# Kernel tuning notes

Measured on AMD Instinct MI355X. Metric: run time of the kernel, lower is better.

The kernel has to match this reference:

```python
"""Hybrid bidirectional encoder trunk (Hymba-style parallel head groups).

Each layer: RMSNorm -> one combined input projection whose columns are split among
  A) chunked gMLP spatial gating (6 heads x 128 ch, 128-position chunks, full 128x128 W_s),
  B) FNet Fourier mixing (4 groups x 128 ch, Re of orthonormal 2-D DFT over (positions, group channels)),
  C) bidirectional S5 diagonal SSM (48 groups x 16 ch, 64 complex states per group, ZOH,
     associative scan each direction, Re(C h) + D u, then GELU + sigmoid GLU),
per-mixer output RMSNorm, concat -> one output projection -> residual; then RMSNorm -> SwiGLU FFN -> residual.
Final RMSNorm. Two request batches share all weights.
Inputs: x_prompt (BATCH, SEQ, D_MODEL), x_sample (DEC_BATCH, DEC_SEQ, D_MODEL).
Outputs: (y_prompt (BATCH, SEQ, D_MODEL), y_sample (DEC_BATCH, DEC_SEQ, D_MODEL)).
"""
import math
import jax, jax.numpy as jnp
from jax import lax

D_MODEL = 2048
BATCH = 4
SEQ = 4096
DEPTH = 2
DEC_BATCH = 2
DEC_SEQ = 4096

MIX_WIDTH = D_MODEL
A_HEADS = 6
A_HEAD_DIM = 128
A_WIDTH = A_HEADS * A_HEAD_DIM
CHUNK = 128
B_HEADS = 4
B_HEAD_DIM = 128
B_WIDTH = B_HEADS * B_HEAD_DIM
C_WIDTH = MIX_WIDTH - A_WIDTH - B_WIDTH
C_GROUP = 16
C_GROUPS = C_WIDTH // C_GROUP
C_STATE = 64
IN_WIDTH = 2 * A_WIDTH + B_WIDTH + C_WIDTH
D_FF = -(-8 * D_MODEL // (3 * 256)) * 256
EPS = 1e-6


def rms_norm(x, g):
    xf = x.astype(jnp.float32)
    y = xf * lax.rsqrt(jnp.mean(xf * xf, axis=-1, keepdims=True) + EPS)
    return (y * g.astype(jnp.float32)).astype(x.dtype)


def gmlp_mixer(z, v_gain, w_s, b_s):
    nb, s, _ = z.shape
    z = jax.nn.gelu(z)
    u, v = jnp.split(z, 2, axis=-1)
    v = rms_norm(v.reshape(nb, s, A_HEADS, A_HEAD_DIM), v_gain.reshape(A_HEADS, A_HEAD_DIM))
    vc = v.reshape(nb, s // CHUNK, CHUNK, A_HEADS, A_HEAD_DIM)
    mixed = jnp.einsum('hqk,bnkhd->bnqhd', w_s, vc) + b_s.T[None, None, :, :, None]
    return u * mixed.reshape(nb, s, A_WIDTH)


def fourier_mixer(z):
    nb, s, _ = z.shape
    zh = z.reshape(nb, s, B_HEADS, B_HEAD_DIM).astype(jnp.float32)
    f = jnp.fft.fft2(zh, axes=(1, 3), norm='ortho').real
    return f.reshape(nb, s, B_WIDTH).astype(z.dtype)


def _complex_diag_scan(a_re, a_im, x_re, x_im, reverse):
    def combine(e1, e2):
        a1r, a1i, x1r, x1i = e1
        a2r, a2i, x2r, x2i = e2
        return (a2r * a1r - a2i * a1i,
                a2r * a1i + a2i * a1r,
                a2r * x1r - a2i * x1i + x2r,
                a2r * x1i + a2i * x1r + x2i)
    ar = jnp.broadcast_to(a_re, x_re.shape)
    ai = jnp.broadcast_to(a_im, x_re.shape)
    _, _, hr, hi = lax.associative_scan(combine, (ar, ai, x_re, x_im), axis=1, reverse=reverse)
    return hr, hi


def s5_mixer(z, lam_re, lam_im, log_step, b_re, b_im, c_re, c_im, d_skip, w_glu, b_glu):
    nb, s, _ = z.shape
    f32 = jnp.float32
    u = z.reshape(nb, s, C_GROUPS, C_GROUP).astype(f32)
    lr = lam_re.astype(f32)
    li = lam_im.astype(f32)
    step = jnp.exp(log_step.astype(f32))[..., None]
    mag = jnp.exp(lr * step)
    ab_re = mag * jnp.cos(li * step)
    ab_im = mag * jnp.sin(li * step)
    den = lr * lr + li * li
    nr = ab_re - 1.0
    q_re = (nr * lr + ab_im * li) / den
    q_im = (ab_im * lr - nr * li) / den
    br = b_re.astype(f32)[None]
    bi = b_im.astype(f32)[None]
    bb_re = q_re[..., None] * br - q_im[..., None] * bi
    bb_im = q_re[..., None] * bi + q_im[..., None] * br
    h_re = 0.0
    h_im = 0.0
    for t, rev in ((0, False), (1, True)):
        xr = jnp.einsum('bsgc,gpc->bsgp', u, bb_re[t])
        xi = jnp.einsum('bsgc,gpc->bsgp', u, bb_im[t])
        hr, hi = _complex_diag_scan(ab_re[t], ab_im[t], xr, xi, rev)
        h_re = h_re + hr
        h_im = h_im + hi
    y = (jnp.einsum('bsgp,gcp->bsgc', h_re, c_re.astype(f32))
         - jnp.einsum('bsgp,gcp->bsgc', h_im, c_im.astype(f32))
         + d_skip.astype(f32).reshape(C_GROUPS, C_GROUP) * u)
    y = jax.nn.gelu(y.reshape(nb, s, C_WIDTH)).astype(z.dtype)
    return y * jax.nn.sigmoid(y @ w_glu + b_glu)


def trunk(x, p):
    for l in range(DEPTH):
        h = rms_norm(x, p['norm1_g'][l])
        zin = h @ p['w_in'][l]
        za = zin[..., :2 * A_WIDTH]
        zb = zin[..., 2 * A_WIDTH:2 * A_WIDTH + B_WIDTH]
        zc = zin[..., 2 * A_WIDTH + B_WIDTH:]
        ya = gmlp_mixer(za, p['a_v_g'][l], p['a_ws'][l], p['a_bs'][l])
        yb = fourier_mixer(zb)
        yc = s5_mixer(zc, p['c_lam_re'][l], p['c_lam_im'][l], p['c_log_step'][l],
                      p['c_b_re'][l], p['c_b_im'][l], p['c_c_re'][l], p['c_c_im'][l],
                      p['c_d'][l], p['c_w_glu'][l], p['c_b_glu'][l])
        og = p['out_norm_g'][l]
        y = jnp.concatenate([
            rms_norm(ya, og[:A_WIDTH]),
            rms_norm(yb, og[A_WIDTH:A_WIDTH + B_WIDTH]),
            rms_norm(yc, og[A_WIDTH + B_WIDTH:])], axis=-1)
        x = x + y @ p['w_out'][l]
        h = rms_norm(x, p['norm2_g'][l])
        x = x + (jax.nn.silu(h @ p['w_gate'][l]) * (h @ p['w_up'][l])) @ p['w_down'][l]
    return rms_norm(x, p['final_g'])


def setup_inputs(seed: int = 0) -> dict:
    key = jax.random.key(seed)
    k = jax.random.split(key, 24)
    f32 = jnp.float32
    nrm = lambda kk, shape, scale: jax.random.normal(kk, shape, f32) * scale
    n_idx = jnp.arange(C_STATE, dtype=f32)
    return {
        'x_prompt': nrm(k[0], (BATCH, SEQ, D_MODEL), 1.0),
        'x_sample': nrm(k[1], (DEC_BATCH, DEC_SEQ, D_MODEL), 1.0),
        'norm1_g': 1.0 + nrm(k[2], (DEPTH, D_MODEL), 0.02),
        'w_in': nrm(k[3], (DEPTH, D_MODEL, IN_WIDTH), D_MODEL ** -0.5),
        'a_v_g': 1.0 + nrm(k[4], (DEPTH, A_WIDTH), 0.02),
        'a_ws': nrm(k[5], (DEPTH, A_HEADS, CHUNK, CHUNK), 0.5 * CHUNK ** -0.5),
        'a_bs': 1.0 + nrm(k[6], (DEPTH, A_HEADS, CHUNK), 0.02),
        'c_lam_re': -0.5 + nrm(k[7], (DEPTH, 2, C_GROUPS, C_STATE), 0.01),
        'c_lam_im': math.pi * n_idx + nrm(k[8], (DEPTH, 2, C_GROUPS, C_STATE), 0.01),
        'c_log_step': jax.random.uniform(k[9], (DEPTH, 2, C_GROUPS), f32, math.log(1e-3), math.log(1e-1)),
        'c_b_re': nrm(k[10], (DEPTH, C_GROUPS, C_STATE, C_GROUP), (2 * C_GROUP) ** -0.5),
        'c_b_im': nrm(k[11], (DEPTH, C_GROUPS, C_STATE, C_GROUP), (2 * C_GROUP) ** -0.5),
        'c_c_re': nrm(k[12], (DEPTH, C_GROUPS, C_GROUP, C_STATE), C_STATE ** -0.5),
        'c_c_im': nrm(k[13], (DEPTH, C_GROUPS, C_GROUP, C_STATE), C_STATE ** -0.5),
        'c_d': nrm(k[14], (DEPTH, C_WIDTH), 1.0),
        'c_w_glu': nrm(k[15], (DEPTH, C_WIDTH, C_WIDTH), C_WIDTH ** -0.5),
        'c_b_glu': nrm(k[16], (DEPTH, C_WIDTH), 0.02),
        'out_norm_g': 1.0 + nrm(k[17], (DEPTH, MIX_WIDTH), 0.02),
        'w_out': nrm(k[18], (DEPTH, MIX_WIDTH, D_MODEL), MIX_WIDTH ** -0.5),
        'norm2_g': 1.0 + nrm(k[19], (DEPTH, D_MODEL), 0.02),
        'w_gate': nrm(k[20], (DEPTH, D_MODEL, D_FF), D_MODEL ** -0.5),
        'w_up': nrm(k[21], (DEPTH, D_MODEL, D_FF), D_MODEL ** -0.5),
        'w_down': nrm(k[22], (DEPTH, D_FF, D_MODEL), D_FF ** -0.5),
        'final_g': 1.0 + nrm(k[23], (D_MODEL,), 0.02),
    }


def reference(x_prompt, x_sample, norm1_g, w_in, a_v_g, a_ws, a_bs, c_lam_re, c_lam_im,
              c_log_step, c_b_re, c_b_im, c_c_re, c_c_im, c_d, c_w_glu, c_b_glu,
              out_norm_g, w_out, norm2_g, w_gate, w_up, w_down, final_g):
    p = dict(norm1_g=norm1_g, w_in=w_in, a_v_g=a_v_g, a_ws=a_ws, a_bs=a_bs,
             c_lam_re=c_lam_re, c_lam_im=c_lam_im, c_log_step=c_log_step,
             c_b_re=c_b_re, c_b_im=c_b_im, c_c_re=c_c_re, c_c_im=c_c_im, c_d=c_d,
             c_w_glu=c_w_glu, c_b_glu=c_b_glu, out_norm_g=out_norm_g, w_out=w_out,
             norm2_g=norm2_g, w_gate=w_gate, w_up=w_up, w_down=w_down, final_g=final_g)
    y_prompt = trunk(x_prompt, p)
    y_sample = trunk(x_sample, p)
    return (y_prompt, y_sample)
```

## Files before the change

### kernel.hip

```cpp
#include <hip/hip_runtime.h>
#include <hip/hip_cooperative_groups.h>
#include <cstdio>
#include <cstdint>
namespace cg = cooperative_groups;

#ifndef MK_ONE_LAUNCH
#define MK_ONE_LAUNCH 1
#endif

#define LAS __attribute__((address_space(3)))
typedef unsigned short bf16_t;
typedef short bf16x8 __attribute__((ext_vector_type(8)));
typedef float f32x4 __attribute__((ext_vector_type(4)));
typedef float f32x2 __attribute__((ext_vector_type(2)));
typedef unsigned u32x4 __attribute__((ext_vector_type(4)));
typedef unsigned u32x2 __attribute__((ext_vector_type(2)));

constexpr int T = 24576, DM = 2048, NBATCH = 6, SEQ = 4096, DFF = 5632, INW = 2816;
constexpr int NGRP = 48, NCHUNK = T / 32;
constexpr float EPS = 1e-6f;
constexpr int NTHREADS = 512;
constexpr int LDS_BYTES = 131072 + 1024;

constexpr size_t WS_WINAC = 0;
constexpr size_t WS_WINBF = WS_WINAC + (size_t)2304 * 2048 * 2;
constexpr size_t WS_WOUT  = WS_WINBF + (size_t)1024 * 2048 * 2;
constexpr size_t WS_WGLU  = WS_WOUT + (size_t)2048 * 2048 * 2;
constexpr size_t WS_WS    = WS_WGLU + (size_t)768 * 768 * 2;
constexpr size_t WS_WGU   = WS_WS + (size_t)6 * 128 * 128 * 2;
constexpr size_t WS_WDOWN = WS_WGU + (size_t)11264 * 2048 * 2;
constexpr size_t WS_DFT   = WS_WDOWN + (size_t)2048 * 5632 * 2;
constexpr size_t WS_AL    = WS_DFT + (size_t)4096 * 8192 * 2;
constexpr size_t WS_SLOT1 = WS_AL + (size_t)48 * 2 * 64 * 2 * 4;
constexpr size_t WS_ACT   = WS_SLOT1 + (size_t)T * 2048 * 2;
constexpr size_t WS_ZINA  = WS_ACT;
constexpr size_t WS_ZFT   = WS_ZINA + (size_t)T * 1536 * 2;
constexpr size_t WS_YCPRE = WS_ZFT;
constexpr size_t WS_UCAT  = WS_ZFT + (size_t)512 * 49152 * 2;
constexpr size_t WS_XS    = WS_UCAT + (size_t)48 * 768 * 768 * 2;
constexpr size_t WS_TE    = WS_XS + (size_t)48 * 768 * 256 * 4;
constexpr size_t WS_GM    = WS_TE + (size_t)48 * 512 * 768 * 2;
constexpr size_t WS_MIXEND = WS_GM + (size_t)48 * 256 * 512 * 2;
constexpr size_t WS_HID   = WS_ACT;
constexpr size_t WS_END   = WS_ACT + (size_t)T * 5632 * 2;
static_assert(WS_MIXEND <= WS_END, "mixer buffers must fit under the FFN hidden buffer");

struct Args { const float* in[24]; float* out; unsigned char* ws; int ph_lo, ph_hi; };

__device__ __forceinline__ int tid_l() { int t = threadIdx.x; asm volatile("" : "+v"(t)); return t; }
__device__ __forceinline__ unsigned cvt_pk_bf16(float lo, float hi) { unsigned r; asm("v_cvt_pk_bf16_f32 %0, %1, %2" : "=v"(r) : "v"(lo), "v"(hi)); return r; }
__device__ __forceinline__ float bf_lo(unsigned w) { return __uint_as_float(w << 16); }
__device__ __forceinline__ float bf_hi(unsigned w) { return __uint_as_float(w & 0xffff0000u); }
__device__ __forceinline__ bf16_t f2bf(float f) { return (bf16_t)(cvt_pk_bf16(f, 0.f) & 0xffffu); }
__device__ __forceinline__ float sigmoid_f(float v) { return __builtin_amdgcn_rcpf(1.0f + __builtin_amdgcn_exp2f(-1.4426950409f * v)); }
__device__ __forceinline__ float gelu_tanh(float x) { const float z = x * (1.5957691216f + 0.0713548163f * x * x); return x * sigmoid_f(z); }
__device__ __forceinline__ float wave_sum(float v) {
#pragma unroll
    for (int o = 32; o >= 1; o >>= 1) v += __shfl_xor(v, o);
    return v;
}

namespace pg8 {
constexpr int BM = 256, BK = 64, HALF = 128, HTB = HALF * BK * 2, STAGE_BYTES = 8 * HTB, NXCD = 8, WGM = 8;
__device__ __forceinline__ int lds_byte(int r, int c) { const int st = (r >> 4) * 2 + (c >> 5), rr = r & 15, cc = c & 31, ob = rr * 64 + cc * 2; return st * 1024 + (ob ^ (((ob >> 9) & 1) << 5)); }
__device__ __forceinline__ void stage_rc(int b, int& R, int& C) { const int st = b / 1024, sb = b % 1024, swz = sb ^ (((sb >> 9) & 1) << 5); R = (st >> 1) * 16 + swz / 64; C = (st & 1) * 32 + (swz % 64) / 2; }
__device__ __forceinline__ int perm32(int rho) { const int n = rho >> 4, i = rho & 15; return 8 * (i >> 2) + 4 * n + (i & 3); }
// ... 167 lines not shown
        const int row0 = u.pm * 256 + wr * 64 + fr, col0 = u.pn * 256 + wc * 32 + 8 * fq;
#pragma unroll
        for (int ai = 0; ai < 2; ++ai)
#pragma unroll
            for (int m = 0; m < 4; ++m) { const int n = row0 + ai * 128 + m * 16;
#pragma unroll
                for (int bj = 0; bj < 2; ++bj) { const int col = col0 + bj * 128, i = col >> 4, c0 = col & 15;
                    *(u32x4*)(ycpre + ((size_t)(n * 32 + i) * 768 + u.grp * 16 + c0)) = pack8(gelu4(acc[ai][bj][m][0]), gelu4(acc[ai][bj][m][1])); } }
    } };
struct EpiGlu { static constexpr bool PERM = true; const bf16_t* ycpre; const float* bias; bf16_t* y;
    __device__ __forceinline__ void operator()(AccRef acc, const Unit& u, int wr, int wc, int fr, int fq) const {
        const int row0 = u.pm * 256 + wr * 64 + fr, col0 = u.pn * 256 + wc * 32 + 8 * fq;
        f32x4 bv[2][2];
#pragma unroll
        for (int bj = 0; bj < 2; ++bj)
#pragma unroll
            for (int n = 0; n < 2; ++n) bv[bj][n] = *(const f32x4*)(bias + col0 + bj * 128 + 4 * n);
#pragma unroll
        for (int ai = 0; ai < 2; ++ai)
#pragma unroll
            for (int m = 0; m < 4; ++m) { const size_t t = (size_t)(row0 + ai * 128 + m * 16);
#pragma unroll
                for (int bj = 0; bj < 2; ++bj) { const int col = col0 + bj * 128;
                    const u32x4 yc = *(const u32x4*)(ycpre + t * 768 + col);
                    const f32x4 v0 = acc[ai][bj][m][0] + bv[bj][0], v1 = acc[ai][bj][m][1] + bv[bj][1];
                    const f32x4 o0 = (f32x4){bf_lo(yc.x) * sigmoid_f(v0[0]), bf_hi(yc.x) * sigmoid_f(v0[1]), bf_lo(yc.y) * sigmoid_f(v0[2]), bf_hi(yc.y) * sigmoid_f(v0[3])};
                    const f32x4 o1 = (f32x4){bf_lo(yc.z) * sigmoid_f(v1[0]), bf_hi(yc.z) * sigmoid_f(v1[1]), bf_lo(yc.w) * sigmoid_f(v1[2]), bf_hi(yc.w) * sigmoid_f(v1[3])};
                    *(u32x4*)(y + t * 2048 + 1280 + col) = pack8(o0, o1); } }
    } };
struct EpiRes { static constexpr bool PERM = false; float* x;
    __device__ __forceinline__ void operator()(AccRef acc, const Unit& u, int wr, int wc, int fr, int fq) const {
        const int row0 = u.pm * 256 + wr * 64 + fr, col0 = u.pn * 256 + wc * 32 + 4 * fq;
#pragma unroll
        for (int ai = 0; ai < 2; ++ai)
#pragma unroll
            for (int m = 0; m < 4; ++m) { float* rowp = x + (size_t)(row0 + ai * 128 + m * 16) * 2048 + col0;
#pragma unroll
                for (int bj = 0; bj < 2; ++bj)
#pragma unroll
                    for (int n = 0; n < 2; ++n) { float* p = rowp + bj * 128 + n * 16; *(f32x4*)p = *(const f32x4*)p + acc[ai][bj][m][n]; }
                asm volatile("" ::: "memory"); }
    } };
struct EpiSwi { static constexpr bool PERM = true; bf16_t* hid;
    __device__ __forceinline__ void operator()(AccRef acc, const Unit& u, int wr, int wc, int fr, int fq) const {
        const int row0 = u.pm * 256 + wr * 64 + fr, col0 = u.pn * 128 + wc * 32 + 8 * fq;
#pragma unroll
        for (int ai = 0; ai < 2; ++ai)
#pragma unroll
            for (int m = 0; m < 4; ++m) {
                f32x4 o[2];
#pragma unroll
                for (int n = 0; n < 2; ++n) { const f32x4 g = acc[ai][0][m][n], up = acc[ai][1][m][n];
                    o[n] = (f32x4){g[0] * sigmoid_f(g[0]) * up[0], g[1] * sigmoid_f(g[1]) * up[1], g[2] * sigmoid_f(g[2]) * up[2], g[3] * sigmoid_f(g[3]) * up[3]}; }
                *(u32x4*)(hid + (size_t)(row0 + ai * 128 + m * 16) * 5632 + col0) = pack8(o[0], o[1]); }
    } };

struct TrDesc { const float* src; int ldsrc, K, c0, nc; bf16_t* dst; int mode, doff; };
__device__ __forceinline__ void transpose_tile(LAS unsigned char* lds, const TrDesc& d, int tile) {
    const int tid = tid_l(), nkt = d.K >> 6, kt = tile % nkt, ct = tile / nkt;
    { const int k = tid >> 3, n8 = (tid & 7) * 8;
      const float* s = d.src + (size_t)(kt * 64 + k) * d.ldsrc + d.c0 + ct * 64 + n8;
      const f32x4 v0 = *(const f32x4*)s, v1 = *(const f32x4*)(s + 4);
      LAS bf16_t* tl = (LAS bf16_t*)lds;
#pragma unroll
      for (int j = 0; j < 4; ++j) { tl[(n8 + j) * 66 + k] = f2bf(v0[j]); tl[(n8 + 4 + j) * 66 + k] = f2bf(v1[j]); } }
    __syncthreads();
    { const int n = tid >> 3, k8 = (tid & 7) * 8;
      const LAS unsigned* p = (const LAS unsigned*)((LAS bf16_t*)lds + n * 66 + k8);
      u32x4 w; w.x = p[0]; w.y = p[1]; w.z = p[2]; w.w = p[3];
      const int cc = ct * 64 + n;
      const int drow = d.mode == 0 ? d.doff + cc : ((cc >> 7) * 256 + (cc & 127) + (d.mode == 2 ? 128 : 0));
      *(u32x4*)(d.dst + (size_t)drow * d.K + kt * 64 + k8) = w; }
    __syncthreads();
}

__device__ __forceinline__ double kd(double c) { asm volatile("" : "+v"(c)); return c; }
__device__ __forceinline__ double exp_d(double x) {
    const double y = x * 0.125; double term = 1.0, sum = 1.0;
#pragma unroll 1
    for (int n = 1; n <= 22; ++n) { term *= y / (double)n; sum += term; }
    sum *= sum; sum *= sum; sum *= sum; return sum;
}
__device__ __forceinline__ void sincos_d(double x, double& s, double& c) {
    const double k = rint(x * kd(0.15915494309189535));
    double r = fma(-k, kd(6.283185307179586232), x); r = fma(-k, kd(2.4492935982947064e-16), r);
    const double y = r * 0.125, my2 = -(y * y);
    double sn = y, cs = 1.0, ts = y, tc = 1.0;
#pragma unroll 1
    for (int n = 1; n <= 10; ++n) { tc *= my2 / (double)((2 * n - 1) * (2 * n)); cs += tc; ts *= my2 / (double)((2 * n) * (2 * n + 1)); sn += ts; }
#pragma unroll 1
    for (int i = 0; i < 3; ++i) { const double c2 = cs * cs - sn * sn, s2 = 2.0 * sn * cs; cs = c2; sn = s2; }
    s = sn; c = cs;
}

__device__ __forceinline__ void s5_prep_group(LAS unsigned char* lds, const Args& a, int l, int g) {
    const int tid = tid_l();
    LAS float* apw = (LAS float*)lds;
    LAS float* bbr = apw + 2 * 33 * 64 * 2;
    LAS float* ccx = bbr + 2 * 64 * 16 * 2;
    LAS float* kt  = ccx + 16 * 64 * 2;
    bf16_t* TEp = (bf16_t*)(a.ws + WS_TE); bf16_t* GMp = (bf16_t*)(a.ws + WS_GM); float* ALp = (float*)(a.ws + WS_AL);
    if (tid < 128) {
        const int dir = tid >> 6, p = tid & 63;
        const double lr = (double)a.in[7][((l * 2 + dir) * 48 + g) * 64 + p], li = (double)a.in[8][((l * 2 + dir) * 48 + g) * 64 + p];
        const double st = exp_d((double)a.in[9][(l * 2 + dir) * 48 + g]);
        const double mag = exp_d(lr * st); double sn, cs; sincos_d(li * st, sn, cs);
        const double ar = mag * cs, ai = mag * sn, den = lr * lr + li * li, nr = ar - 1.0;
        const double qr = (nr * lr + ai * li) / den, qi = (ai * lr - nr * li) / den;
        double pr = 1.0, pi = 0.0;
        for (int tau = 0; tau <= 32; ++tau) { apw[((dir * 33 + tau) * 64 + p) * 2] = (float)pr; apw[((dir * 33 + tau) * 64 + p) * 2 + 1] = (float)pi;
            const double nr2 = pr * ar - pi * ai, ni2 = pr * ai + pi * ar; pr = nr2; pi = ni2; }
        ALp[((g * 2 + dir) * 64 + p) * 2] = apw[((dir * 33 + 32) * 64 + p) * 2]; ALp[((g * 2 + dir) * 64 + p) * 2 + 1] = apw[((dir * 33 + 32) * 64 + p) * 2 + 1];
        for (int c = 0; c < 16; ++c) { const double br = (double)a.in[10][((l * 48 + g) * 64 + p) * 16 + c], bi = (double)a.in[11][((l * 48 + g) * 64 + p) * 16 + c];
            bbr[((dir * 64 + p) * 16 + c) * 2] = (float)(qr * br - qi * bi); bbr[((dir * 64 + p) * 16 + c) * 2 + 1] = (float)(qr * bi + qi * br); }
    }
    for (int idx = tid; idx < 1024; idx += NTHREADS) { const int c = idx >> 6, p = idx & 63;
        ccx[idx * 2] = a.in[12][((l * 48 + g) * 16 + c) * 64 + p]; ccx[idx * 2 + 1] = a.in[13][((l * 48 + g) * 16 + c) * 64 + p]; }
    __syncthreads();
    for (int o = tid; o < 16384; o += NTHREADS) { const int dir = o >> 13, tau = (o >> 8) & 31, c = (o >> 4) & 15, c2 = o & 15;
        float s = 0.f;
        for (int p = 0; p < 64; ++p) { const float Cr = ccx[(c * 64 + p) * 2], Ci = ccx[(c * 64 + p) * 2 + 1];
            const float wr_ = apw[((dir * 33 + tau) * 64 + p) * 2], wi_ = apw[((dir * 33 + tau) * 64 + p) * 2 + 1];
            const float cwr = Cr * wr_ - Ci * wi_, cwi = Cr * wi_ + Ci * wr_;
            const float Br = bbr[((dir * 64 + p) * 16 + c2) * 2], Bi = bbr[((dir * 64 + p) * 16 + c2) * 2 + 1];
            s += cwr * Br - cwi * Bi; }
        kt[o] = s; }
    __syncthreads();
    {
        const int i = tid >> 4, c = tid & 15;
        bf16_t* rowp = TEp + ((size_t)g * 512 + tid) * 768;
        const float dsk = a.in[14][l * 768 + g * 16 + c];
        for (int j = 0; j < 32; ++j) {
            float v[16];
            if (j < i) {
#pragma unroll
                for (int c2 = 0; c2 < 16; ++c2) v[c2] = kt[(((i - j)) * 16 + c) * 16 + c2];
            } else if (j > i) {
#pragma unroll
                for (int c2 = 0; c2 < 16; ++c2) v[c2] = kt[((32 + (j - i)) * 16 + c) * 16 + c2];
            } else {
#pragma unroll
                for (int c2 = 0; c2 < 16; ++c2) v[c2] = kt[(c) * 16 + c2] + kt[((32) * 16 + c) * 16 + c2] + (c2 == c ? dsk : 0.f);
            }
            u32x4 w0, w1; w0.x = cvt_pk_bf16(v[0], v[1]); w0.y = cvt_pk_bf16(v[2], v[3]); w0.z = cvt_pk_bf16(v[4], v[5]); w0.w = cvt_pk_bf16(v[6], v[7]);
            w1.x = cvt_pk_bf16(v[8], v[9]); w1.y = cvt_pk_bf16(v[10], v[11]); w1.z = cvt_pk_bf16(v[12], v[13]); w1.w = cvt_pk_bf16(v[14], v[15]);
            *(u32x4*)(rowp + j * 16) = w0; *(u32x4*)(rowp + j * 16 + 8) = w1;
        }
        for (int dir = 0; dir < 2; ++dir) { const int e = dir == 0 ? i + 1 : 32 - i;
            for (int p4 = 0; p4 < 64; p4 += 4) { unsigned w[4];
#pragma unroll
                for (int q = 0; q < 4; ++q) { const int p = p4 + q; const float Cr = ccx[(c * 64 + p) * 2], Ci = ccx[(c * 64 + p) * 2 + 1];
                    const float wr_ = apw[((dir * 33 + e) * 64 + p) * 2], wi_ = apw[((dir * 33 + e) * 64 + p) * 2 + 1];
                    w[q] = cvt_pk_bf16(Cr * wr_ - Ci * wi_, -(Cr * wi_ + Ci * wr_)); }
                u32x4 ww; ww.x = w[0]; ww.y = w[1]; ww.z = w[2]; ww.w = w[3];
                *(u32x4*)(rowp + 512 + dir * 128 + p4 * 2) = ww; } }
    }
    {
        const int row = tid >> 1, half = tid & 1, dir = row >> 7, p = (row >> 1) & 63, ri = row & 1;
        bf16_t* rowp = GMp + ((size_t)g * 256 + row) * 512;
        for (int jj = 0; jj < 16; ++jj) { const int j = half * 16 + jj, e = dir == 0 ? 31 - j : j;
            const float wr_ = apw[((dir * 33 + e) * 64 + p) * 2], wi_ = apw[((dir * 33 + e) * 64 + p) * 2 + 1];
            float v[16];
#pragma unroll
            for (int c2 = 0; c2 < 16; ++c2) { const float Br = bbr[((dir * 64 + p) * 16 + c2) * 2], Bi = bbr[((dir * 64 + p) * 16 + c2) * 2 + 1];
                v[c2] = ri == 0 ? wr_ * Br - wi_ * Bi : wr_ * Bi + wi_ * Br; }
            u32x4 w0, w1; w0.x = cvt_pk_bf16(v[0], v[1]); w0.y = cvt_pk_bf16(v[2], v[3]); w0.z = cvt_pk_bf16(v[4], v[5]); w0.w = cvt_pk_bf16(v[6], v[7]);
            w1.x = cvt_pk_bf16(v[8], v[9]); w1.y = cvt_pk_bf16(v[10], v[11]); w1.z = cvt_pk_bf16(v[12], v[13]); w1.w = cvt_pk_bf16(v[14], v[15]);
            *(u32x4*)(rowp + j * 16) = w0; *(u32x4*)(rowp + j * 16 + 8) = w1; }
    }
    __syncthreads();
}

__device__ __forceinline__ void winbf_task(LAS unsigned char* lds, const float* w_in_l, bf16_t* dst, int task) {
    const int tid = tid_l(), g = task & 3, k0 = (task >> 2) * 64;
    LAS float* Wt = (LAS float*)lds;
    LAS float* tc = Wt + 64 * 128; LAS float* ts = tc + 128;
    { const int k = tid >> 3, c16 = (tid & 7) * 16; const float* s = w_in_l + (size_t)(k0 + k) * INW + 1536 + g * 128 + c16;
#pragma unroll
      for (int q = 0; q < 4; ++q) *(LAS f32x4*)(Wt + k * 128 + c16 + q * 4) = *(const f32x4*)(s + q * 4); }
    if (tid < 128) { float sn, cs; sincospif((float)tid * (1.0f / 64.0f), &sn, &cs); tc[tid] = cs; ts[tid] = sn; }
    __syncthreads();
    const int cp = tid & 127, kq = tid >> 7;
    float aC[16], aS[16];
#pragma unroll
    for (int kk = 0; kk < 16; ++kk) { aC[kk] = 0.f; aS[kk] = 0.f; }
    for (int c = 0; c < 128; ++c) { const int idx = (c * cp) & 127; const float vc = tc[idx], vs = ts[idx];
#pragma unroll
        for (int kk = 0; kk < 16; ++kk) { const float w = Wt[(kq * 16 + kk) * 128 + c]; aC[kk] += w * vc; aS[kk] += w * vs; } }
    bf16_t* dc = dst + (size_t)(g * 128 + cp) * 2048 + k0 + kq * 16; bf16_t* ds = dst + (size_t)(512 + g * 128 + cp) * 2048 + k0 + kq * 16;
    u32x4 w; w.x = cvt_pk_bf16(aC[0], aC[1]); w.y = cvt_pk_bf16(aC[2], aC[3]); w.z = cvt_pk_bf16(aC[4], aC[5]); w.w = cvt_pk_bf16(aC[6], aC[7]); *(u32x4*)dc = w;
    w.x = cvt_pk_bf16(aC[8], aC[9]); w.y = cvt_pk_bf16(aC[10], aC[11]); w.z = cvt_pk_bf16(aC[12], aC[13]); w.w = cvt_pk_bf16(aC[14], aC[15]); *(u32x4*)(dc + 8) = w;
    w.x = cvt_pk_bf16(aS[0], aS[1]); w.y = cvt_pk_bf16(aS[2], aS[3]); w.z = cvt_pk_bf16(aS[4], aS[5]); w.w = cvt_pk_bf16(aS[6], aS[7]); *(u32x4*)ds = w;
    w.x = cvt_pk_bf16(aS[8], aS[9]); w.y = cvt_pk_bf16(aS[10], aS[11]); w.z = cvt_pk_bf16(aS[12], aS[13]); w.w = cvt_pk_bf16(aS[14], aS[15]); *(u32x4*)(ds + 8) = w;
    __syncthreads();
}

__device__ __forceinline__ void dft_gen(LAS unsigned char* lds, bf16_t* dft, int bx, int G) {
    const int tid = tid_l();
    LAS float* tab = (LAS float*)lds;
    for (int i = tid; i < 4096; i += NTHREADS) tab[i] = cospif((float)i * (1.0f / 2048.0f)) * 0.0013810679320049757f;
    __syncthreads();
    for (int k = bx; k < 4096; k += G)
        for (int e8 = tid; e8 < 1024; e8 += NTHREADS) { const int col8 = e8 * 8, ri = col8 >> 12, n0 = col8 & 4095; float v[8];
// ... 108 lines not shown
    for (int s = 0; s < 128; ++s) { const int c = dir == 0 ? s : 127 - s; const size_t chunk = (size_t)g * 768 + b * 128 + c;
        const f32x2 x = *(const f32x2*)(xs + chunk * 256 + dir * 128 + p * 2);
        *(unsigned*)(ucat + chunk * 768 + 512 + dir * 128 + p * 2) = cvt_pk_bf16(hr, hi);
        const float nr = aL.x * hr - aL.y * hi + x.x, ni = aL.x * hi + aL.y * hr + x.y; hr = nr; hi = ni; }
}

constexpr int N_PHASES = 23;
__global__ void __launch_bounds__(NTHREADS, 2) mega_fwd(Args a) {
    extern __shared__ __attribute__((aligned(16))) unsigned char lds_raw[];
    LAS unsigned char* lds = (LAS unsigned char*)lds_raw;
    cg::grid_group grid = cg::this_grid();
#define WINAC ((bf16_t*)(ws + WS_WINAC))
#define WINBF ((bf16_t*)(ws + WS_WINBF))
#define WOUT  ((bf16_t*)(ws + WS_WOUT))
#define WGLU  ((bf16_t*)(ws + WS_WGLU))
#define WSB   ((bf16_t*)(ws + WS_WS))
#define WGU   ((bf16_t*)(ws + WS_WGU))
#define WDOWN ((bf16_t*)(ws + WS_WDOWN))
#define DFT   ((bf16_t*)(ws + WS_DFT))
#define AL    ((float*)(ws + WS_AL))
#define SLOT1 ((bf16_t*)(ws + WS_SLOT1))
#define ZINA  ((bf16_t*)(ws + WS_ZINA))
#define ZFT   ((bf16_t*)(ws + WS_ZFT))
#define YCPRE ((bf16_t*)(ws + WS_YCPRE))
#define UCAT  ((bf16_t*)(ws + WS_UCAT))
#define XS    ((float*)(ws + WS_XS))
#define TE    ((bf16_t*)(ws + WS_TE))
#define GM    ((bf16_t*)(ws + WS_GM))
#define HID   ((bf16_t*)(ws + WS_HID))
    int ph = 0;
#ifndef ONLY_PH
#define ONLY_PH -1
#endif
#define PH_BEGIN(k) if ((ONLY_PH < 0 || ONLY_PH == (k)) && ph >= a.ph_lo && ph < a.ph_hi) { unsigned char* ws = a.ws; float* X = a.out; int bx = blockIdx.x, G = gridDim.x; asm volatile("; PHASEMARK %4" : "+s"(ws), "+s"(X), "+s"(bx), "+s"(G) : "i"(k));
#define PH_END   if (ph + 1 < a.ph_hi) grid.sync(); } ++ph;

#pragma unroll 1
    for (int l = 0; l < 2; ++l) {
        PH_BEGIN(0)
            for (int g = bx; g < NGRP; g += G) s5_prep_group(lds, a, l, g);
            for (int t = bx; t < 128; t += G) winbf_task(lds, a.in[3] + (size_t)l * 2048 * INW, WINBF, t);
            if (l == 0) dft_gen(lds, DFT, bx, G);
            {
                const float* s = a.in[5] + (size_t)l * 6 * 128 * 128;
                for (int i = bx * NTHREADS + tid_l(); i < 6 * 128 * 128 / 2; i += G * NTHREADS) ((unsigned*)WSB)[i] = cvt_pk_bf16(s[2 * i], s[2 * i + 1]);
            }
            {
                const TrDesc td[7] = {
                    {a.in[3] + (size_t)l * 2048 * INW, INW, 2048, 0, 1536, WINAC, 0, 0},
                    {a.in[3] + (size_t)l * 2048 * INW, INW, 2048, 2048, 768, WINAC, 0, 1536},
                    {a.in[18] + (size_t)l * 2048 * 2048, 2048, 2048, 0, 2048, WOUT, 0, 0},
                    {a.in[15] + (size_t)l * 768 * 768, 768, 768, 0, 768, WGLU, 0, 0},
                    {a.in[20] + (size_t)l * 2048 * DFF, DFF, 2048, 0, DFF, WGU, 1, 0},
                    {a.in[21] + (size_t)l * 2048 * DFF, DFF, 2048, 0, DFF, WGU, 2, 0},
                    {a.in[22] + (size_t)l * DFF * 2048, 2048, DFF, 0, 2048, WDOWN, 0, 0}};
                const int ntile[7] = {32 * 24, 32 * 12, 32 * 32, 12 * 12, 32 * 88, 32 * 88, 88 * 32};
#pragma unroll
                for (int m = 0; m < 7; ++m) for (int t = bx; t < ntile[m]; t += G) transpose_tile(lds, td[m], t);
            }
            if (l == 0) rms_rows<0>(a.in[0], a.in[1], X, a.in[2], SLOT1, bx, G);
            else        rms_rows<1>(nullptr, nullptr, X, a.in[2] + l * 2048, SLOT1, bx, G);
        PH_END
        PH_BEGIN(1)
            { pg8::Sched S{(const char*)SLOT1, (const char*)WINAC, 0, 0, 2048, 2048, T / 256, 9, 1, G, bx}; EpiWin E{ZINA, UCAT}; pg8::gemm_phase(lds, S, 2048, E); }
            { pg8::Sched S{(const char*)WINBF, (const char*)SLOT1, 0, 0, 2048, 2048, 4, T / 256, 1, G, bx}; EpiZft E{ZFT}; pg8::gemm_phase(lds, S, 2048, E); }
        PH_END
        PH_BEGIN(2)
            const int nF = (G * 3) / 4, nR = G - nF;
            if (bx < nF) { pg8::Sched S{(const char*)DFT, (const char*)ZFT, 0, 8192 * 2, 8192, 49152, 16, 2, NBATCH, nF, bx}; EpiFour E{SLOT1}; pg8::gemm_phase(lds, S, 8192, E); }
            else {
                { pg8::Sched S{(const char*)UCAT, (const char*)GM, (long)768 * 768 * 2, (long)256 * 512 * 2, 768, 512, 3, 1, NGRP, nR, bx - nF}; EpiXs E{XS}; pg8::gemm_phase(lds, S, 512, E); }
                for (int t = bx - nF; t < 192 * 6; t += nR) gmlp_task(lds, ZINA, WSB, a.in[4] + l * 768, a.in[6] + l * 768, SLOT1, t);
            }
        PH_END
        PH_BEGIN(3)
            carry_scan(XS, AL, UCAT, bx);
        PH_END
        PH_BEGIN(4)
            { pg8::Sched S{(const char*)UCAT, (const char*)TE, (long)768 * 768 * 2, (long)512 * 768 * 2, 768, 768, 3, 2, NGRP, G, bx}; EpiYc E{YCPRE}; pg8::gemm_phase(lds, S, 768, E); }
        PH_END
        PH_BEGIN(5)
            { pg8::Sched S{(const char*)YCPRE, (const char*)WGLU, 0, 0, 768, 768, T / 256, 3, 1, G, bx}; EpiGlu E{YCPRE, a.in[16] + l * 768, SLOT1}; pg8::gemm_phase(lds, S, 768, E); }
        PH_END
        PH_BEGIN(6)
            outnorm_rows(SLOT1, a.in[17] + l * 2048, bx, G);
        PH_END
        PH_BEGIN(7)
            { pg8::Sched S{(const char*)SLOT1, (const char*)WOUT, 0, 0, 2048, 2048, T / 256, 8, 1, G, bx}; EpiRes E{X}; pg8::gemm_phase(lds, S, 2048, E); }
        PH_END
        PH_BEGIN(8)
            rms_rows<1>(nullptr, nullptr, X, a.in[19] + l * 2048, SLOT1, bx, G);
        PH_END
        PH_BEGIN(9)
            { pg8::Sched S{(const char*)SLOT1, (const char*)WGU, 0, 0, 2048, 2048, T / 256, 44, 1, G, bx}; EpiSwi E{HID}; pg8::gemm_phase(lds, S, 2048, E); }
        PH_END
        PH_BEGIN(10)
            { pg8::Sched S{(const char*)HID, (const char*)WDOWN, 0, 0, DFF, DFF, T / 256, 8, 1, G, bx}; EpiRes E{X}; pg8::gemm_phase(lds, S, DFF, E); }
        PH_END
    }
    PH_BEGIN(11)
        rms_rows<2>(nullptr, nullptr, X, a.in[23], nullptr, bx, G);
    PH_END
#undef PH_BEGIN
#undef PH_END
}

extern "C" void kernel_launch(void* const* d_in, const int* in_sizes, int n_in, void* d_out, int out_size, void* d_ws, size_t ws_size, hipStream_t stream) {
    static int grid = 0;
    if (grid == 0) {
// ... 25 lines not shown
```

Before: 5.892 ms.

## Split S5 prep into parallel tasks, widen transpose tiles, batch residual loads

The per-group S5 kernel-table construction is split into finer tasks. A k-table stage runs over 48×8 blocks, and the Toeplitz expansion moves into phase 3, where it runs alongside the carry scan on otherwise idle blocks. The precomputed power tables and k-tables now go to global workspace. Weight-transpose tiles grow to cover 256 columns, and the residual epilogue issues all its loads before its stores. Block-index offsets are changed to balance work across phases, and a PROBE_DUP macro is added for timing experiments. The aim is to shorten the serial prep phase, which is dominated by a few blocks, at the cost of extra global traffic.

```diff
diff --git a/kernel.hip b/kernel.hip
--- a/kernel.hip
+++ b/kernel.hip
@@ -31,7 +31,9 @@
 constexpr size_t WS_WDOWN = WS_WGU + (size_t)11264 * 2048 * 2;
 constexpr size_t WS_DFT   = WS_WDOWN + (size_t)2048 * 5632 * 2;
 constexpr size_t WS_AL    = WS_DFT + (size_t)4096 * 8192 * 2;
-constexpr size_t WS_SLOT1 = WS_AL + (size_t)48 * 2 * 64 * 2 * 4;
+constexpr size_t WS_APW   = WS_AL + (size_t)48 * 2 * 64 * 2 * 4;
+constexpr size_t WS_KT    = WS_APW + (size_t)48 * 2 * 33 * 64 * 2 * 4;
+constexpr size_t WS_SLOT1 = WS_KT + (size_t)48 * 2 * 32 * 256 * 4;
 constexpr size_t WS_ACT   = WS_SLOT1 + (size_t)T * 2048 * 2;
 constexpr size_t WS_ZINA  = WS_ACT;
 constexpr size_t WS_ZFT   = WS_ZINA + (size_t)T * 1536 * 2;
@@ -265,14 +267,22 @@
     __device__ __forceinline__ void operator()(AccRef acc, const Unit& u, int wr, int wc, int fr, int fq) const {
         const int row0 = u.pm * 256 + wr * 64 + fr, col0 = u.pn * 256 + wc * 32 + 4 * fq;
 #pragma unroll
-        for (int ai = 0; ai < 2; ++ai)
-#pragma unroll
-            for (int m = 0; m < 4; ++m) { float* rowp = x + (size_t)(row0 + ai * 128 + m * 16) * 2048 + col0;
+        for (int ai = 0; ai < 2; ++ai) {
+            float* base = x + (size_t)(row0 + ai * 128) * 2048 + col0;
+            f32x4 ld[4][2][2];
+#pragma unroll
+            for (int m = 0; m < 4; ++m)
 #pragma unroll
                 for (int bj = 0; bj < 2; ++bj)
 #pragma unroll
-                    for (int n = 0; n < 2; ++n) { float* p = rowp + bj * 128 + n * 16; *(f32x4*)p = *(const f32x4*)p + acc[ai][bj][m][n]; }
-                asm volatile("" ::: "memory"); }
+                    for (int n = 0; n < 2; ++n) ld[m][bj][n] = *(const f32x4*)(base + (size_t)m * 16 * 2048 + bj * 128 + n * 16);
+#pragma unroll
+            for (int m = 0; m < 4; ++m)
+#pragma unroll
+                for (int bj = 0; bj < 2; ++bj)
+#pragma unroll
+                    for (int n = 0; n < 2; ++n) *(f32x4*)(base + (size_t)m * 16 * 2048 + bj * 128 + n * 16) = ld[m][bj][n] + acc[ai][bj][m][n];
+            asm volatile("" ::: "memory"); }
     } };
 struct EpiSwi { static constexpr bool PERM = true; bf16_t* hid;
     __device__ __forceinline__ void operator()(AccRef acc, const Unit& u, int wr, int wc, int fr, int fq) const {
@@ -291,19 +301,25 @@
 struct TrDesc { const float* src; int ldsrc, K, c0, nc; bf16_t* dst; int mode, doff; };
 __device__ __forceinline__ void transpose_tile(LAS unsigned char* lds, const TrDesc& d, int tile) {
     const int tid = tid_l(), nkt = d.K >> 6, kt = tile % nkt, ct = tile / nkt;
+    LAS bf16_t* tl = (LAS bf16_t*)lds;
     { const int k = tid >> 3, n8 = (tid & 7) * 8;
-      const float* s = d.src + (size_t)(kt * 64 + k) * d.ldsrc + d.c0 + ct * 64 + n8;
-      const f32x4 v0 = *(const f32x4*)s, v1 = *(const f32x4*)(s + 4);
-      LAS bf16_t* tl = (LAS bf16_t*)lds;
-#pragma unroll
-      for (int j = 0; j < 4; ++j) { tl[(n8 + j) * 66 + k] = f2bf(v0[j]); tl[(n8 + 4 + j) * 66 + k] = f2bf(v1[j]); } }
+      const float* s = d.src + (size_t)(kt * 64 + k) * d.ldsrc + d.c0 + ct * 256 + n8;
+      f32x4 v[4][2];
+#pragma unroll
+      for (int q = 0; q < 4; ++q) { v[q][0] = *(const f32x4*)(s + q * 64); v[q][1] = *(const f32x4*)(s + q * 64 + 4); }
+#pragma unroll
+      for (int q = 0; q < 4; ++q)
+#pragma unroll
+          for (int j = 0; j < 4; ++j) { tl[(q * 64 + n8 + j) * 66 + k] = f2bf(v[q][0][j]); tl[(q * 64 + n8 + 4 + j) * 66 + k] = f2bf(v[q][1][j]); } }
     __syncthreads();
     { const int n = tid >> 3, k8 = (tid & 7) * 8;
-      const LAS unsigned* p = (const LAS unsigned*)((LAS bf16_t*)lds + n * 66 + k8);
-      u32x4 w; w.x = p[0]; w.y = p[1]; w.z = p[2]; w.w = p[3];
-      const int cc = ct * 64 + n;
-      const int drow = d.mode == 0 ? d.doff + cc : ((cc >> 7) * 256 + (cc & 127) + (d.mode == 2 ? 128 : 0));
-      *(u32x4*)(d.dst + (size_t)drow * d.K + kt * 64 + k8) = w; }
+#pragma unroll
+      for (int q = 0; q < 4; ++q) {
+          const LAS unsigned* p = (const LAS unsigned*)(tl + (q * 64 + n) * 66 + k8);
+          u32x4 w; w.x = p[0]; w.y = p[1]; w.z = p[2]; w.w = p[3];
+          const int cc = ct * 256 + q * 64 + n;
+          const int drow = d.mode == 0 ? d.doff + cc : ((cc >> 7) * 256 + (cc & 127) + (d.mode == 2 ? 128 : 0));
+          *(u32x4*)(d.dst + (size_t)drow * d.K + kt * 64 + k8) = w; } }
     __syncthreads();
 }
 
@@ -326,68 +342,33 @@
     s = sn; c = cs;
 }
 
-__device__ __forceinline__ void s5_prep_group(LAS unsigned char* lds, const Args& a, int l, int g) {
+__device__ __forceinline__ void s5_disc(const Args& a, int l, int g, int dir, int p, double& ar, double& ai, double& qr, double& qi) {
+    const double lr = (double)a.in[7][((l * 2 + dir) * 48 + g) * 64 + p], li = (double)a.in[8][((l * 2 + dir) * 48 + g) * 64 + p];
+    const double st = exp_d((double)a.in[9][(l * 2 + dir) * 48 + g]);
+    const double mag = exp_d(lr * st); double sn, cs; sincos_d(li * st, sn, cs);
+    ar = mag * cs; ai = mag * sn; const double den = lr * lr + li * li, nr = ar - 1.0;
+    qr = (nr * lr + ai * li) / den; qi = (ai * lr - nr * li) / den;
+}
+__device__ __forceinline__ void s5_group_a(LAS unsigned char* lds, const Args& a, int l, int g) {
     const int tid = tid_l();
     LAS float* apw = (LAS float*)lds;
     LAS float* bbr = apw + 2 * 33 * 64 * 2;
-    LAS float* ccx = bbr + 2 * 64 * 16 * 2;
-    LAS float* kt  = ccx + 16 * 64 * 2;
-    bf16_t* TEp = (bf16_t*)(a.ws + WS_TE); bf16_t* GMp = (bf16_t*)(a.ws + WS_GM); float* ALp = (float*)(a.ws + WS_AL);
+    bf16_t* GMp = (bf16_t*)(a.ws + WS_GM); float* ALp = (float*)(a.ws + WS_AL); float* APWp = (float*)(a.ws + WS_APW);
     if (tid < 128) {
         const int dir = tid >> 6, p = tid & 63;
-        const double lr = (double)a.in[7][((l * 2 + dir) * 48 + g) * 64 + p], li = (double)a.in[8][((l * 2 + dir) * 48 + g) * 64 + p];
-        const double st = exp_d((double)a.in[9][(l * 2 + dir) * 48 + g]);
-        const double mag = exp_d(lr * st); double sn, cs; sincos_d(li * st, sn, cs);
-        const double ar = mag * cs, ai = mag * sn, den = lr * lr + li * li, nr = ar - 1.0;
-        const double qr = (nr * lr + ai * li) / den, qi = (ai * lr - nr * li) / den;
+        double ar, ai, qr, qi; s5_disc(a, l, g, dir, p, ar, ai, qr, qi);
         double pr = 1.0, pi = 0.0;
-        for (int tau = 0; tau <= 32; ++tau) { apw[((dir * 33 + tau) * 64 + p) * 2] = (float)pr; apw[((dir * 33 + tau) * 64 + p) * 2 + 1] = (float)pi;
+#pragma unroll 1
+        for (int tau = 0; tau <= 32; ++tau) { const float fr_ = (float)pr, fi_ = (float)pi;
+            apw[((dir * 33 + tau) * 64 + p) * 2] = fr_; apw[((dir * 33 + tau) * 64 + p) * 2 + 1] = fi_;
+            *(f32x2*)(APWp + ((size_t)((g * 2 + dir) * 33 + tau) * 64 + p) * 2) = (f32x2){fr_, fi_};
             const double nr2 = pr * ar - pi * ai, ni2 = pr * ai + pi * ar; pr = nr2; pi = ni2; }
         ALp[((g * 2 + dir) * 64 + p) * 2] = apw[((dir * 33 + 32) * 64 + p) * 2]; ALp[((g * 2 + dir) * 64 + p) * 2 + 1] = apw[((dir * 33 + 32) * 64 + p) * 2 + 1];
+#pragma unroll 1
         for (int c = 0; c < 16; ++c) { const double br = (double)a.in[10][((l * 48 + g) * 64 + p) * 16 + c], bi = (double)a.in[11][((l * 48 + g) * 64 + p) * 16 + c];
             bbr[((dir * 64 + p) * 16 + c) * 2] = (float)(qr * br - qi * bi); bbr[((dir * 64 + p) * 16 + c) * 2 + 1] = (float)(qr * bi + qi * br); }
     }
-    for (int idx = tid; idx < 1024; idx += NTHREADS) { const int c = idx >> 6, p = idx & 63;
-        ccx[idx * 2] = a.in[12][((l * 48 + g) * 16 + c) * 64 + p]; ccx[idx * 2 + 1] = a.in[13][((l * 48 + g) * 16 + c) * 64 + p]; }
-    __syncthreads();
-    for (int o = tid; o < 16384; o += NTHREADS) { const int dir = o >> 13, tau = (o >> 8) & 31, c = (o >> 4) & 15, c2 = o & 15;
-        float s = 0.f;
-        for (int p = 0; p < 64; ++p) { const float Cr = ccx[(c * 64 + p) * 2], Ci = ccx[(c * 64 + p) * 2 + 1];
-            const float wr_ = apw[((dir * 33 + tau) * 64 + p) * 2], wi_ = apw[((dir * 33 + tau) * 64 + p) * 2 + 1];
-            const float cwr = Cr * wr_ - Ci * wi_, cwi = Cr * wi_ + Ci * wr_;
-            const float Br = bbr[((dir * 64 + p) * 16 + c2) * 2], Bi = bbr[((dir * 64 + p) * 16 + c2) * 2 + 1];
-            s += cwr * Br - cwi * Bi; }
-        kt[o] = s; }
-    __syncthreads();
-    {
-        const int i = tid >> 4, c = tid & 15;
-        bf16_t* rowp = TEp + ((size_t)g * 512 + tid) * 768;
-        const float dsk = a.in[14][l * 768 + g * 16 + c];
-        for (int j = 0; j < 32; ++j) {
-            float v[16];
-            if (j < i) {
-#pragma unroll
-                for (int c2 = 0; c2 < 16; ++c2) v[c2] = kt[(((i - j)) * 16 + c) * 16 + c2];
-            } else if (j > i) {
-#pragma unroll
-                for (int c2 = 0; c2 < 16; ++c2) v[c2] = kt[((32 + (j - i)) * 16 + c) * 16 + c2];
-            } else {
-#pragma unroll
-                for (int c2 = 0; c2 < 16; ++c2) v[c2] = kt[(c) * 16 + c2] + kt[((32) * 16 + c) * 16 + c2] + (c2 == c ? dsk : 0.f);
-            }
-            u32x4 w0, w1; w0.x = cvt_pk_bf16(v[0], v[1]); w0.y = cvt_pk_bf16(v[2], v[3]); w0.z = cvt_pk_bf16(v[4], v[5]); w0.w = cvt_pk_bf16(v[6], v[7]);
-            w1.x = cvt_pk_bf16(v[8], v[9]); w1.y = cvt_pk_bf16(v[10], v[11]); w1.z = cvt_pk_bf16(v[12], v[13]); w1.w = cvt_pk_bf16(v[14], v[15]);
-            *(u32x4*)(rowp + j * 16) = w0; *(u32x4*)(rowp + j * 16 + 8) = w1;
-        }
-        for (int dir = 0; dir < 2; ++dir) { const int e = dir == 0 ? i + 1 : 32 - i;
-            for (int p4 = 0; p4 < 64; p4 += 4) { unsigned w[4];
-#pragma unroll
-                for (int q = 0; q < 4; ++q) { const int p = p4 + q; const float Cr = ccx[(c * 64 + p) * 2], Ci = ccx[(c * 64 + p) * 2 + 1];
-                    const float wr_ = apw[((dir * 33 + e) * 64 + p) * 2], wi_ = apw[((dir * 33 + e) * 64 + p) * 2 + 1];
-                    w[q] = cvt_pk_bf16(Cr * wr_ - Ci * wi_, -(Cr * wi_ + Ci * wr_)); }
-                u32x4 ww; ww.x = w[0]; ww.y = w[1]; ww.z = w[2]; ww.w = w[3];
-                *(u32x4*)(rowp + 512 + dir * 128 + p4 * 2) = ww; } }
-    }
+    __syncthreads();
     {
         const int row = tid >> 1, half = tid & 1, dir = row >> 7, p = (row >> 1) & 63, ri = row & 1;
         bf16_t* rowp = GMp + ((size_t)g * 256 + row) * 512;
@@ -402,6 +383,70 @@
             *(u32x4*)(rowp + j * 16) = w0; *(u32x4*)(rowp + j * 16 + 8) = w1; }
     }
     __syncthreads();
+}
+__device__ __forceinline__ void s5_ktab(LAS unsigned char* lds, const Args& a, int l, int task) {
+    const int tid = tid_l(), g = task >> 3, dir = (task >> 2) & 1, tb = task & 3;
+    LAS float* ap8 = (LAS float*)lds;
+    LAS float* bbr = ap8 + 8 * 64 * 2;
+    LAS float* ccx = bbr + 64 * 16 * 2;
+    LAS float* cw  = ccx + 16 * 64 * 2;
+    float* KTp = (float*)(a.ws + WS_KT);
+    if (tid < 64) {
+        const int p = tid; double ar, ai, qr, qi; s5_disc(a, l, g, dir, p, ar, ai, qr, qi);
+        double pr = 1.0, pi = 0.0;
+#pragma unroll 1
+        for (int t = 0; t < tb * 8; ++t) { const double nr2 = pr * ar - pi * ai, ni2 = pr * ai + pi * ar; pr = nr2; pi = ni2; }
+#pragma unroll 1
+        for (int t = 0; t < 8; ++t) { ap8[(t * 64 + p) * 2] = (float)pr; ap8[(t * 64 + p) * 2 + 1] = (float)pi;
+            const double nr2 = pr * ar - pi * ai, ni2 = pr * ai + pi * ar; pr = nr2; pi = ni2; }
+#pragma unroll 1
+        for (int c = 0; c < 16; ++c) { const double br = (double)a.in[10][((l * 48 + g) * 64 + p) * 16 + c], bi = (double)a.in[11][((l * 48 + g) * 64 + p) * 16 + c];
+            bbr[(p * 16 + c) * 2] = (float)(qr * br - qi * bi); bbr[(p * 16 + c) * 2 + 1] = (float)(qr * bi + qi * br); }
+    }
+    for (int idx = tid; idx < 1024; idx += NTHREADS) { const int c = idx >> 6, p = idx & 63;
+        ccx[idx * 2] = a.in[12][((l * 48 + g) * 16 + c) * 64 + p]; ccx[idx * 2 + 1] = a.in[13][((l * 48 + g) * 16 + c) * 64 + p]; }
+    __syncthreads();
+    for (int idx = tid; idx < 8192; idx += NTHREADS) { const int t = idx >> 10, cp = idx & 1023, p = idx & 63;
+        const float Cr = ccx[cp * 2], Ci = ccx[cp * 2 + 1], wr_ = ap8[(t * 64 + p) * 2], wi_ = ap8[(t * 64 + p) * 2 + 1];
+        cw[idx * 2] = Cr * wr_ - Ci * wi_; cw[idx * 2 + 1] = Cr * wi_ + Ci * wr_; }
+    __syncthreads();
+#pragma unroll
+    for (int k = 0; k < 4; ++k) { const int o = tid + k * NTHREADS, t = o >> 8, c = (o >> 4) & 15, c2 = o & 15;
+        float s = 0.f;
+        for (int p = 0; p < 64; ++p) s += cw[((t * 16 + c) * 64 + p) * 2] * bbr[(p * 16 + c2) * 2] - cw[((t * 16 + c) * 64 + p) * 2 + 1] * bbr[(p * 16 + c2) * 2 + 1];
+        KTp[((size_t)((g * 2 + dir) * 32 + tb * 8 + t)) * 256 + c * 16 + c2] = s; }
+    __syncthreads();
+}
+__device__ __forceinline__ void s5_te(const Args& a, int l, int task) {
+    const int tid = tid_l(), g = task >> 2, qd = task & 3, r = tid >> 2, sub = tid & 3, i = qd * 8 + (r >> 4), c = r & 15;
+    const float* KTp = (const float*)(a.ws + WS_KT); const float* APWp = (const float*)(a.ws + WS_APW);
+    bf16_t* rowp = (bf16_t*)(a.ws + WS_TE) + ((size_t)g * 512 + i * 16 + c) * 768;
+    const float dsk = a.in[14][l * 768 + g * 16 + c];
+    const float* kf = KTp + (size_t)((g * 2 + 0) * 32) * 256 + c * 16; const float* kb = KTp + (size_t)((g * 2 + 1) * 32) * 256 + c * 16;
+#pragma unroll 2
+    for (int jj = 0; jj < 8; ++jj) { const int j = sub * 8 + jj;
+        f32x4 v[4];
+        if (j < i) {
+#pragma unroll
+            for (int q = 0; q < 4; ++q) v[q] = *(const f32x4*)(kf + (i - j) * 256 + q * 4);
+        } else if (j > i) {
+#pragma unroll
+            for (int q = 0; q < 4; ++q) v[q] = *(const f32x4*)(kb + (j - i) * 256 + q * 4);
+        } else {
+#pragma unroll
+            for (int q = 0; q < 4; ++q) { v[q] = *(const f32x4*)(kf + q * 4) + *(const f32x4*)(kb + q * 4);
+#pragma unroll
+                for (int e = 0; e < 4; ++e) v[q][e] += (q * 4 + e == c) ? dsk : 0.f; }
+        }
+        *(u32x4*)(rowp + j * 16) = pack8(v[0], v[1]); *(u32x4*)(rowp + j * 16 + 8) = pack8(v[2], v[3]); }
+    { const int dir = sub >> 1, p0 = (sub & 1) * 32, e = dir == 0 ? i + 1 : 32 - i;
+      const float* cr = a.in[12] + ((l * 48 + g) * 16 + c) * 64 + p0; const float* ci = a.in[13] + ((l * 48 + g) * 16 + c) * 64 + p0;
+      const float* aw = APWp + ((size_t)((g * 2 + dir) * 33 + e) * 64 + p0) * 2;
+#pragma unroll 2
+      for (int p4 = 0; p4 < 32; p4 += 4) { const f32x4 Cr = *(const f32x4*)(cr + p4), Ci = *(const f32x4*)(ci + p4), w0 = *(const f32x4*)(aw + p4 * 2), w1 = *(const f32x4*)(aw + p4 * 2 + 4);
+          u32x4 ww; ww.x = cvt_pk_bf16(Cr[0] * w0[0] - Ci[0] * w0[1], -(Cr[0] * w0[1] + Ci[0] * w0[0])); ww.y = cvt_pk_bf16(Cr[1] * w0[2] - Ci[1] * w0[3], -(Cr[1] * w0[3] + Ci[1] * w0[2]));
+          ww.z = cvt_pk_bf16(Cr[2] * w1[0] - Ci[2] * w1[1], -(Cr[2] * w1[1] + Ci[2] * w1[0])); ww.w = cvt_pk_bf16(Cr[3] * w1[2] - Ci[3] * w1[3], -(Cr[3] * w1[3] + Ci[3] * w1[2]));
+          *(u32x4*)(rowp + 512 + dir * 128 + (p0 + p4) * 2) = ww; } }
 }
 
 __device__ __forceinline__ void winbf_task(LAS unsigned char* lds, const float* w_in_l, bf16_t* dst, int task) {
@@ -576,14 +621,18 @@
 #ifndef ONLY_PH
 #define ONLY_PH -1
 #endif
-#define PH_BEGIN(k) if ((ONLY_PH < 0 || ONLY_PH == (k)) && ph >= a.ph_lo && ph < a.ph_hi) { unsigned char* ws = a.ws; float* X = a.out; int bx = blockIdx.x, G = gridDim.x; asm volatile("; PHASEMARK %4" : "+s"(ws), "+s"(X), "+s"(bx), "+s"(G) : "i"(k));
-#define PH_END   if (ph + 1 < a.ph_hi) grid.sync(); } ++ph;
+#ifndef PROBE_DUP
+#define PROBE_DUP -1
+#endif
+#define PH_BEGIN(k) if ((ONLY_PH < 0 || ONLY_PH == (k)) && ph >= a.ph_lo && ph < a.ph_hi) { const int nrep_ = ((k) == PROBE_DUP) ? 2 : 1; for (int rep_ = 0; rep_ < nrep_; ++rep_) { unsigned char* ws = a.ws; float* X = a.out; int bx = blockIdx.x, G = gridDim.x; asm volatile("; PHASEMARK %4" : "+s"(ws), "+s"(X), "+s"(bx), "+s"(G) : "i"(k));
+#define PH_END   if (rep_ + 1 < nrep_) grid.sync(); } if (ph + 1 < a.ph_hi) grid.sync(); } ++ph;
 
 #pragma unroll 1
     for (int l = 0; l < 2; ++l) {
         PH_BEGIN(0)
-            for (int g = bx; g < NGRP; g += G) s5_prep_group(lds, a, l, g);
-            for (int t = bx; t < 128; t += G) winbf_task(lds, a.in[3] + (size_t)l * 2048 * INW, WINBF, t);
+            for (int g = bx; g < NGRP; g += G) s5_group_a(lds, a, l, g);
+            for (int t = G - 1 - bx; t < NGRP * 8; t += G) s5_ktab(lds, a, l, t);
+            for (int t = (bx + G - 48) % G; t < 128; t += G) winbf_task(lds, a.in[3] + (size_t)l * 2048 * INW, WINBF, t);
             if (l == 0) dft_gen(lds, DFT, bx, G);
             {
                 const float* s = a.in[5] + (size_t)l * 6 * 128 * 128;
@@ -598,7 +647,7 @@
                     {a.in[20] + (size_t)l * 2048 * DFF, DFF, 2048, 0, DFF, WGU, 1, 0},
                     {a.in[21] + (size_t)l * 2048 * DFF, DFF, 2048, 0, DFF, WGU, 2, 0},
                     {a.in[22] + (size_t)l * DFF * 2048, 2048, DFF, 0, 2048, WDOWN, 0, 0}};
-                const int ntile[7] = {32 * 24, 32 * 12, 32 * 32, 12 * 12, 32 * 88, 32 * 88, 88 * 32};
+                const int ntile[7] = {32 * 6, 32 * 3, 32 * 8, 12 * 3, 32 * 22, 32 * 22, 88 * 8};
 #pragma unroll
                 for (int m = 0; m < 7; ++m) for (int t = bx; t < ntile[m]; t += G) transpose_tile(lds, td[m], t);
             }
@@ -607,7 +656,7 @@
         PH_END
         PH_BEGIN(1)
             { pg8::Sched S{(const char*)SLOT1, (const char*)WINAC, 0, 0, 2048, 2048, T / 256, 9, 1, G, bx}; EpiWin E{ZINA, UCAT}; pg8::gemm_phase(lds, S, 2048, E); }
-            { pg8::Sched S{(const char*)WINBF, (const char*)SLOT1, 0, 0, 2048, 2048, 4, T / 256, 1, G, bx}; EpiZft E{ZFT}; pg8::gemm_phase(lds, S, 2048, E); }
+            { pg8::Sched S{(const char*)WINBF, (const char*)SLOT1, 0, 0, 2048, 2048, 4, T / 256, 1, G, G - 1 - bx}; EpiZft E{ZFT}; pg8::gemm_phase(lds, S, 2048, E); }
         PH_END
         PH_BEGIN(2)
             const int nF = (G * 3) / 4, nR = G - nF;
@@ -618,7 +667,8 @@
             }
         PH_END
         PH_BEGIN(3)
-            carry_scan(XS, AL, UCAT, bx);
+            if (bx < 72) carry_scan(XS, AL, UCAT, bx);
+            else for (int t = bx - 72; t < NGRP * 4; t += G - 72) s5_te(a, l, t);
         PH_END
         PH_BEGIN(4)
             { pg8::Sched S{(const char*)UCAT, (const char*)TE, (long)768 * 768 * 2, (long)512 * 768 * 2, 768, 768, 3, 2, NGRP, G, bx}; EpiYc E{YCPRE}; pg8::gemm_phase(lds, S, 768, E); }
```

Result: faster. 5.767 ms (-2.1%).
